# Kernel optimization log

Hardware: AMD Instinct MI355X
Metric: run time of the kernel (lower is better)

The kernel has to match this reference:

```python
import jax, jax.numpy as jnp
from jax import lax

D_MODEL = 2048
BATCH = 1
SEQ = 16384
DEPTH = 1

HEAD_DIM = 128
ROPE_THETA = 10000.0
Q_BLOCK = 128
LN_EPS = 1e-5
DEEPNORM_ALPHA = (2 * DEPTH) ** 0.25
DEEPNORM_BETA = (8 * DEPTH) ** -0.25
FFN_HIDDEN = 256 * ((8 * D_MODEL // 3 + 255) // 256)

NSA_HEADS = 8
NSA_KV_GROUPS = 2
NSA_HPG = NSA_HEADS // NSA_KV_GROUPS
CMP_BLOCK = 32
CMP_STRIDE = 16
CMP_HIDDEN = 2 * HEAD_DIM
SEL_BLOCK = 64
SEL_TOPK = 16
WIN = 512

DIL_PATTERNS = ((128, 1), (512, 4), (2048, 16))
N_DIL = len(DIL_PATTERNS)
DIL_HPG = 4
DIL_HEADS = N_DIL * DIL_HPG

NSA_Q_W = NSA_HEADS * HEAD_DIM
NSA_KV_W = NSA_KV_GROUPS * HEAD_DIM
NSA_GATE_W = NSA_HEADS * 3
DIL_W = DIL_HEADS * HEAD_DIM
IN_SIZES = (NSA_Q_W, NSA_KV_W, NSA_KV_W, NSA_KV_W, NSA_KV_W, NSA_KV_W, NSA_KV_W, NSA_GATE_W,
            DIL_W, DIL_W, DIL_W, D_MODEL, D_MODEL)
IN_WIDTH = sum(IN_SIZES)
BRANCH_A_W = NSA_HEADS * HEAD_DIM
BRANCH_B_W = DIL_HPG * HEAD_DIM


def _layer_norm(x, g, b):
    xf = x.astype(jnp.float32)
    mu = jnp.mean(xf, -1, keepdims=True)
    var = jnp.mean(jnp.square(xf - mu), -1, keepdims=True)
    y = (xf - mu) * lax.rsqrt(var + LN_EPS) * g.astype(jnp.float32) + b.astype(jnp.float32)
    return y.astype(x.dtype)


def _swiglu(x, w_gate, w_up, w_down):
    return (jax.nn.silu(x @ w_gate) * (x @ w_up)) @ w_down


def _rope(x):
    s = x.shape[-2]
    inv = ROPE_THETA ** (-jnp.arange(0, HEAD_DIM, 2, dtype=jnp.float32) / HEAD_DIM)
    ang = jnp.arange(s, dtype=jnp.float32)[:, None] * inv[None, :]
    cos, sin = jnp.cos(ang), jnp.sin(ang)
    x1, x2 = jnp.split(x.astype(jnp.float32), 2, axis=-1)
    return jnp.concatenate([x1 * cos - x2 * sin, x2 * cos + x1 * sin], -1).astype(x.dtype)


def _masked_softmax(s, mask):
    s = jnp.where(mask, s, -jnp.inf)
    m = jnp.max(s, -1, keepdims=True)
    m = jnp.where(jnp.isfinite(m), m, 0.0)
    e = jnp.exp(s - m)
    d = jnp.sum(e, -1, keepdims=True)
    return e / jnp.where(d > 0, d, 1.0)


def _compress(t, pos, w1, w2):
    s = t.shape[2]
    n_cmp = (s - CMP_BLOCK) // CMP_STRIDE + 1
    idx = jnp.arange(n_cmp)[:, None] * CMP_STRIDE + jnp.arange(CMP_BLOCK)[None, :]
    blk = t[:, :, idx] + pos.astype(t.dtype)
    blk = blk.reshape(blk.shape[:3] + (CMP_BLOCK * HEAD_DIM,))
    return jax.nn.gelu(blk @ w1) @ w2


def _nsa(q, k_cmp, v_cmp, k_slc, v_slc, k_win, v_win, gate_logits,
         ck_pos, ck_w1, ck_w2, cv_pos, cv_w1, cv_w2):
    b, _, s, _ = q.shape
    G, HPG, dh = NSA_KV_GROUPS, NSA_HPG, HEAD_DIM
    scale = dh ** -0.5
    q_plain = q.reshape(b, G, HPG, s, dh)
    q_rot = _rope(q).reshape(b, G, HPG, s, dh)
    kc = _compress(k_cmp, ck_pos, ck_w1, ck_w2)
    vc = _compress(v_cmp, cv_pos, cv_w1, cv_w2)
    n_cmp = kc.shape[2]
    n_sel = s // SEL_BLOCK
    top = min(SEL_TOPK, n_sel)
    cmp_end = jnp.arange(n_cmp) * CMP_STRIDE + CMP_BLOCK - 1
    c0 = jnp.arange(n_cmp) * CMP_STRIDE
    s0 = jnp.arange(n_sel) * SEL_BLOCK
    overlap = jnp.clip(jnp.minimum(c0[:, None] + CMP_BLOCK, s0[None, :] + SEL_BLOCK)
                       - jnp.maximum(c0[:, None], s0[None, :]), 0)
    cmp_to_sel = overlap.astype(jnp.float32) / CMP_STRIDE
    ks = _rope(k_slc).reshape(b, G, n_sel, SEL_BLOCK, dh)
    vs = v_slc.reshape(b, G, n_sel, SEL_BLOCK, dh)
    pad = ((0, 0), (0, 0), (WIN, 0), (0, 0))
    kw = jnp.pad(_rope(k_win), pad)
    vw = jnp.pad(v_win, pad)
    gates = jax.nn.sigmoid(gate_logits.astype(jnp.float32)).reshape(b, s, G, HPG, 3).transpose(0, 2, 3, 1, 4)
    bi = jnp.arange(b)[:, None, None, None]
    gi = jnp.arange(G)[None, :, None, None]
    blk_id = jnp.arange(n_sel)

    def block(i):
        start = i * Q_BLOCK
        t = start + jnp.arange(Q_BLOCK)
        qc = lax.dynamic_slice_in_dim(q_plain, start, Q_BLOCK, axis=3)
        qr = lax.dynamic_slice_in_dim(q_rot, start, Q_BLOCK, axis=3)
        sc = jnp.einsum('bghqd,bgnd->bghqn', qc, kc).astype(jnp.float32) * scale
        pc = _masked_softmax(sc, cmp_end[None, :] <= t[:, None])
        o_cmp = jnp.einsum('bghqn,bgnd->bghqd', pc.astype(vc.dtype), vc)
        imp = jnp.einsum('bghqn,nj->bgqj', pc, cmp_to_sel)
        cur = t // SEL_BLOCK
        valid = blk_id[None, :] <= cur[:, None]
        forced = (blk_id[None, :] == 0) | (blk_id[None, :] == cur[:, None]) | (blk_id[None, :] == cur[:, None] - 1)
        imp = jnp.where(valid, jnp.where(forced, jnp.inf, imp), -jnp.inf)
        _, top_idx = lax.top_k(imp, top)
        k_sel = ks[bi, gi, top_idx].reshape(b, G, Q_BLOCK, top * SEL_BLOCK, dh)
        v_sel = vs[bi, gi, top_idx].reshape(b, G, Q_BLOCK, top * SEL_BLOCK, dh)
        kpos = (top_idx[..., None] * SEL_BLOCK + jnp.arange(SEL_BLOCK)).reshape(b, G, Q_BLOCK, top * SEL_BLOCK)
        sel_mask = kpos <= t[:, None]
        ssl = jnp.einsum('bghqd,bgqkd->bghqk', qr, k_sel).astype(jnp.float32) * scale
        ps = _masked_softmax(ssl, sel_mask[:, :, None])
        o_slc = jnp.einsum('bghqk,bgqkd->bghqd', ps.astype(v_sel.dtype), v_sel)
        kwb = lax.dynamic_slice_in_dim(kw, start, Q_BLOCK + WIN, axis=2)
        vwb = lax.dynamic_slice_in_dim(vw, start, Q_BLOCK + WIN, axis=2)
        wpos = start - WIN + jnp.arange(Q_BLOCK + WIN)
        wmask = (wpos[None, :] >= 0) & (wpos[None, :] <= t[:, None]) & (wpos[None, :] > t[:, None] - WIN)
        sw = jnp.einsum('bghqd,bgkd->bghqk', qr, kwb).astype(jnp.float32) * scale
        pw = _masked_softmax(sw, wmask)
        o_win = jnp.einsum('bghqk,bgkd->bghqd', pw.astype(vwb.dtype), vwb)
        g = lax.dynamic_slice_in_dim(gates, start, Q_BLOCK, axis=3)
        o = g[..., 0:1] * o_cmp + g[..., 1:2] * o_slc + g[..., 2:3] * o_win
        return o.astype(q.dtype)

    out = lax.map(block, jnp.arange(s // Q_BLOCK))
    return out.transpose(1, 0, 4, 2, 3, 5).reshape(b, s, NSA_HEADS * dh)


def _dilated(q, k, v):
    b, _, s, dh = q.shape
    scale = dh ** -0.5
    qg = q.reshape(b, N_DIL, DIL_HPG, s, dh)
    kg = k.reshape(b, N_DIL, DIL_HPG, s, dh)
    vg = v.reshape(b, N_DIL, DIL_HPG, s, dh)

    def block(i):
        start = i * Q_BLOCK
        t = start + jnp.arange(Q_BLOCK)
        qb = lax.dynamic_slice_in_dim(qg, start, Q_BLOCK, axis=3)
        outs, lses = [], []
        for gidx, (win, dil) in enumerate(DIL_PATTERNS):
            n_keys = win // dil + 1
            kpos = t[:, None] - dil * jnp.arange(n_keys)[None, :]
            idx = jnp.maximum(kpos, 0)
            kk = kg[:, gidx][:, :, idx]
            vv = vg[:, gidx][:, :, idx]
            sc = jnp.einsum('bhqd,bhqkd->bhqk', qb[:, gidx], kk).astype(jnp.float32) * scale
            sc = jnp.where(kpos >= 0, sc, -jnp.inf)
            lse = jax.nn.logsumexp(sc, axis=-1)
            p = jnp.exp(sc - lse[..., None])
            outs.append(jnp.einsum('bhqk,bhqkd->bhqd', p.astype(vv.dtype), vv).astype(jnp.float32))
            lses.append(lse)
        w = jax.nn.softmax(jnp.stack(lses), axis=0)
        o = jnp.sum(w[..., None] * jnp.stack(outs), axis=0)
        return o.astype(q.dtype)

    out = lax.map(block, jnp.arange(s // Q_BLOCK))
    return out.transpose(1, 0, 3, 2, 4).reshape(b, s, DIL_HPG * dh)


def _mixer(h, w_in, ck_pos, ck_w1, ck_w2, cv_pos, cv_w1, cv_w2, w_branch_a, w_branch_b, w_o):
    b, s, _ = h.shape
    proj = h @ w_in
    points, acc = [], 0
    for size in IN_SIZES[:-1]:
        acc += size
        points.append(acc)
    (q_a, kc, vc, ksl, vsl, kwn, vwn, g_nsa, q_b, k_b, v_b, g_a, g_b) = jnp.split(proj, points, axis=-1)

    def heads(t, n):
        return t.reshape(b, s, n, HEAD_DIM).transpose(0, 2, 1, 3)

    y_a = _nsa(heads(q_a, NSA_HEADS), heads(kc, NSA_KV_GROUPS), heads(vc, NSA_KV_GROUPS),
               heads(ksl, NSA_KV_GROUPS), heads(vsl, NSA_KV_GROUPS), heads(kwn, NSA_KV_GROUPS),
               heads(vwn, NSA_KV_GROUPS), g_nsa, ck_pos, ck_w1, ck_w2, cv_pos, cv_w1, cv_w2) @ w_branch_a
    y_b = _dilated(_rope(heads(q_b, DIL_HEADS)), _rope(heads(k_b, DIL_HEADS)), heads(v_b, DIL_HEADS)) @ w_branch_b
    merged = jax.nn.sigmoid(g_a) * y_a + jax.nn.sigmoid(g_b) * y_b
    return merged @ w_o


def setup_inputs(seed: int = 0) -> dict:
    key = jax.random.key(seed)
    ks = jax.random.split(key, 26)
    L = DEPTH

    def nrm(k, shape, scale):
        return jax.random.normal(k, shape, jnp.float32) * scale

    def gain(k):
        return 1.0 + nrm(k, (L, D_MODEL), 0.02)

    return {
        "x": nrm(ks[0], (BATCH, SEQ, D_MODEL), 1.0),
        "ffn1_w_gate": nrm(ks[1], (L, D_MODEL, FFN_HIDDEN), D_MODEL ** -0.5),
        "ffn1_w_up": nrm(ks[2], (L, D_MODEL, FFN_HIDDEN), D_MODEL ** -0.5),
        "ffn1_w_down": nrm(ks[3], (L, FFN_HIDDEN, D_MODEL), DEEPNORM_BETA * FFN_HIDDEN ** -0.5),
        "ln_ffn1_g": gain(ks[4]),
        "ln_ffn1_b": nrm(ks[5], (L, D_MODEL), 0.02),
        "w_in": nrm(ks[6], (L, D_MODEL, IN_WIDTH), D_MODEL ** -0.5),
        "cmp_k_pos": nrm(ks[7], (L, CMP_BLOCK, HEAD_DIM), 0.1),
        "cmp_k_w1": nrm(ks[8], (L, CMP_BLOCK * HEAD_DIM, CMP_HIDDEN), (CMP_BLOCK * HEAD_DIM) ** -0.5),
        "cmp_k_w2": nrm(ks[9], (L, CMP_HIDDEN, HEAD_DIM), CMP_HIDDEN ** -0.5),
        "cmp_v_pos": nrm(ks[10], (L, CMP_BLOCK, HEAD_DIM), 0.1),
        "cmp_v_w1": nrm(ks[11], (L, CMP_BLOCK * HEAD_DIM, CMP_HIDDEN), (CMP_BLOCK * HEAD_DIM) ** -0.5),
        "cmp_v_w2": nrm(ks[12], (L, CMP_HIDDEN, HEAD_DIM), CMP_HIDDEN ** -0.5),
        "w_branch_a": nrm(ks[13], (L, BRANCH_A_W, D_MODEL), BRANCH_A_W ** -0.5),
        "w_branch_b": nrm(ks[14], (L, BRANCH_B_W, D_MODEL), BRANCH_B_W ** -0.5),
        "w_o": nrm(ks[15], (L, D_MODEL, D_MODEL), DEEPNORM_BETA * D_MODEL ** -0.5),
        "ln_mix_g": gain(ks[16]),
        "ln_mix_b": nrm(ks[17], (L, D_MODEL), 0.02),
        "ffn2_w_gate": nrm(ks[18], (L, D_MODEL, FFN_HIDDEN), D_MODEL ** -0.5),
        "ffn2_w_up": nrm(ks[19], (L, D_MODEL, FFN_HIDDEN), D_MODEL ** -0.5),
        "ffn2_w_down": nrm(ks[20], (L, FFN_HIDDEN, D_MODEL), DEEPNORM_BETA * FFN_HIDDEN ** -0.5),
        "ln_ffn2_g": gain(ks[21]),
        "ln_ffn2_b": nrm(ks[22], (L, D_MODEL), 0.02),
    }
# ... rest of the reference not shown
```

## Files before the change

kernel.hip:

```cpp
#include <hip/hip_runtime.h>
#include <hip/hip_cooperative_groups.h>
#include <cstdio>
#include <cstdint>
#include <cmath>
namespace cg = cooperative_groups;

#define LAS __attribute__((address_space(3)))
typedef unsigned short bf16_t;
typedef short bf16x8 __attribute__((ext_vector_type(8)));
typedef short s16x4 __attribute__((ext_vector_type(4)));
typedef float f32x4 __attribute__((ext_vector_type(4)));
typedef float f32x2 __attribute__((ext_vector_type(2)));
typedef unsigned u32x4 __attribute__((ext_vector_type(4)));
typedef unsigned u32x2 __attribute__((ext_vector_type(2)));

constexpr int S = 16384, DM = 2048, FF = 5632, NGU = 2 * FF, NWIN = 11520, WIN_SRC = 11288, PLD = 6144, NOLD = 1536;
constexpr float ALPHA = 1.189207115002721f;
constexpr float LN_EPS = 1e-5f;
constexpr float SL2 = 0.08838834764831845f * 1.4426950408889634f;
constexpr int PC_QA = 0, PC_KC = 1024, PC_VC = 1280, PC_QB = 1536, PC_KB = 3072, PC_VB = 4608;
constexpr size_t MiB = 1u << 20;
constexpr size_t WS_WAB = 1 * MiB, WS_WO = 13 * MiB, WS_CW1K = 21 * MiB, WS_CW1V = 23 * MiB, WS_CW2K = 25 * MiB, WS_CW2V = 25 * MiB + 65536, WS_CBIAS = 25 * MiB + 131072;
constexpr size_t WS_KC = 26 * MiB, WS_VC = 26 * MiB + 524288, WS_GN = 27 * MiB;
constexpr size_t WS_HF = 32 * MiB, WS_HB = 160 * MiB, WS_BIG = 224 * MiB;
constexpr size_t WS_GU = WS_BIG, WS_DN = WS_BIG + 44 * MiB, WS_ACT = WS_BIG + 66 * MiB;
constexpr size_t WS_PROJ = WS_BIG, WS_KSLF = WS_BIG + 192 * MiB, WS_VSLF = WS_BIG + 200 * MiB, WS_KWNF = WS_BIG + 208 * MiB, WS_VWNF = WS_BIG + 216 * MiB, WS_ROPE = WS_BIG + 224 * MiB;
constexpr size_t WS_WIN = 466 * MiB, WS_NSAOUT = 466 * MiB, WS_END = 514 * MiB;

constexpr int VROW = 288, VBUF_BYTES = 32 * VROW;
constexpr int IMP_LD = 260;
constexpr int OUT_OFF = VBUF_BYTES + 4 * IMP_LD * 4 + 256 + 512;
constexpr int WAVE_LDS = OUT_OFF + 4096;
constexpr int LDS_BYTES = 147456;
static_assert(8 * WAVE_LDS + 16 <= LDS_BYTES && 131072 <= LDS_BYTES, "LDS map");

typedef __bf16 bf16x2_t __attribute__((ext_vector_type(2)));
__device__ __forceinline__ unsigned cvt_pk_bf16(float lo, float hi) { f32x2 v = {lo, hi}; bf16x2_t b = __builtin_convertvector(v, bf16x2_t); return __builtin_bit_cast(unsigned, b); }
__device__ __forceinline__ float bf2f(unsigned short b) { return __uint_as_float(((unsigned)b) << 16); }
__device__ __forceinline__ float bflo(unsigned w) { return __uint_as_float(w << 16); }
__device__ __forceinline__ float bfhi(unsigned w) { return __uint_as_float(w & 0xffff0000u); }
__device__ __forceinline__ float fsigmoid(float x) { return __builtin_amdgcn_rcpf(1.f + __expf(-x)); }
__device__ __forceinline__ float wave_sum(float v) {
#pragma unroll
    for (int o = 1; o < 64; o <<= 1) v += __shfl_xor(v, o);
    return v;
}
__device__ __forceinline__ u32x4 pack8(const f32x4 a, const f32x4 b) { u32x4 w; w.x = cvt_pk_bf16(a[0], a[1]); w.y = cvt_pk_bf16(a[2], a[3]); w.z = cvt_pk_bf16(b[0], b[1]); w.w = cvt_pk_bf16(b[2], b[3]); return w; }

namespace pg8 {
constexpr int BM = 256, BK = 64, HALF = 128, HTB = HALF * BK * 2, STAGE_BYTES = 8 * HTB, NXCD = 8, WGM = 8;
__host__ __device__ __forceinline__ int lds_byte(int r, int c) { const int st = (r >> 4) * 2 + (c >> 5), rr = r & 15, cc = c & 31, ob = rr * 64 + cc * 2; return st * 1024 + (ob ^ (((ob >> 9) & 1) << 5)); }
__host__ __device__ __forceinline__ void stage_rc(int b, int& R, int& C) { const int st = b / 1024, sb = b % 1024, swz = sb ^ (((sb >> 9) & 1) << 5); R = (st >> 1) * 16 + swz / 64; C = (st & 1) * 32 + (swz % 64) / 2; }
__host__ __device__ __forceinline__ int perm32(int rho) { const int n = rho >> 4, i = rho & 15; return 8 * (i >> 2) + 4 * n + (i & 3); }
struct Unit { int pm, pn; };
struct Gemm { const bf16_t* A; const bf16_t* Bt; int M, N, K, lda, ldb; };
struct StaticOrder {
    int nM, nN, nwg, G, c;
    __device__ void init(int M, int N, int G_, int c_) { nM = M / BM; nN = N / BM; nwg = nM * nN; G = G_; c = c_; }
    __device__ bool next(int i, Unit& u) const {
        const long L = (long)i * G + c; if (L >= nwg) return false;
        int wgid = (int)L; { const int q = nwg / NXCD, r = nwg % NXCD, xcd = wgid % NXCD, off = wgid / NXCD; wgid = (xcd < r ? xcd * (q + 1) : r * (q + 1) + (xcd - r) * q) + off; }
        const int nig = WGM * nN, gid = wgid / nig, fm = gid * WGM, gsz = (nM - fm) < WGM ? (nM - fm) : WGM;
        u.pm = fm + ((wgid % nig) % gsz); u.pn = (wgid % nig) / gsz; return true;
    }
};
typedef f32x4 Acc[2][2][4][2];

template <class Epi>
__device__ __forceinline__ void gemm_phase(LAS unsigned char* lds, const Gemm g, const StaticOrder& S_, const Epi& E, const int tid) {
    const int wid = __builtin_amdgcn_readfirstlane(tid >> 6), lane = tid & 63, wr = wid >> 2, wc = wid & 3, fr = lane & 15, fq = lane >> 4;
    const int K = g.K, nt = K / BK;
    unsigned voffA[2], voffB[2];
#pragma unroll
    for (int i = 0; i < 2; ++i) { int R, C; stage_rc(tid * 16 + i * 8192, R, C); const int Rb = Epi::PERM ? ((R & ~31) + perm32(R & 31)) : R;
        voffA[i] = (unsigned)(R * g.lda + C) * 2u; voffB[i] = (unsigned)(Rb * g.ldb + C) * 2u; }
    const size_t kstep = (size_t)(BK * 2);
    const size_t hstepA = (size_t)HALF * g.lda * 2, hstepB = (size_t)HALF * g.ldb * 2;
    const size_t tstepA = 2 * hstepA, tstepB = 2 * hstepB;
    const unsigned ldsw = (unsigned)wid * 1024u;
    const int aoff = lds_byte(wr * 64 + fr, fq * 8), boff = lds_byte(wc * 32 + fr, fq * 8);
#define PG8_SA(b, h) (((b) * 2 + (h)) * HTB)
#define PG8_SB(b, h) ((4 + (b) * 2 + (h)) * HTB)
#define PG8_STAGE(bufoff, gbase, voff) do { _Pragma("unroll") for (int _i = 0; _i < 2; ++_i) \
        __builtin_amdgcn_global_load_lds((const unsigned*)((const char*)(gbase) + (voff)[_i]), (LAS unsigned*)(lds + (bufoff) + ldsw + _i * 8192), 16, 0, 0); } while (0)
#define PG8_LDA(dst, b, h) do { _Pragma("unroll") for (int m = 0; m < 4; ++m) _Pragma("unroll") for (int k = 0; k < 2; ++k) dst[m][k] = *(const LAS bf16x8*)(lds + PG8_SA(b, h) + aoff + m * 2048 + k * 1024); } while (0)
#define PG8_LDB(dst, b, h) do { _Pragma("unroll") for (int n = 0; n < 2; ++n) _Pragma("unroll") for (int k = 0; k < 2; ++k) dst[n][k] = *(const LAS bf16x8*)(lds + PG8_SB(b, h) + boff + n * 2048 + k * 1024); } while (0)
#define PG8_MMA(ai, bj, At, Bt) do { __builtin_amdgcn_s_setprio(1); _Pragma("unroll") for (int m = 0; m < 4; ++m) _Pragma("unroll") for (int n = 0; n < 2; ++n) _Pragma("unroll") for (int k = 0; k < 2; ++k) \
        acc[ai][bj][m][n] = __builtin_amdgcn_mfma_f32_16x16x32_bf16(Bt[n][k], At[m][k], acc[ai][bj][m][n], 0, 0, 0); __builtin_amdgcn_s_setprio(0); } while (0)
#define PG8_WAIT_V(n) asm volatile("s_waitcnt vmcnt(" #n ")" ::: "memory")
#define PG8_WAIT_L(n) asm volatile("s_waitcnt lgkmcnt(" #n ")" ::: "memory")
#define PG8_BAR __builtin_amdgcn_s_barrier()
#define PG8_SCHED __builtin_amdgcn_sched_barrier(0)
    Unit cur, nxt; int ui = 0;
    if (!S_.next(0, cur)) return;
    Acc acc;
#pragma unroll
    for (int a = 0; a < 2; ++a)
#pragma unroll
// ... 50 lines not shown
#undef PG8_MMA
#undef PG8_WAIT_V
#undef PG8_WAIT_L
#undef PG8_BAR
#undef PG8_SCHED
}
}

struct EpiSwiglu {
    static constexpr bool PERM = true;
    bf16_t* O;
    __device__ __forceinline__ void operator()(const pg8::Acc& acc, const pg8::Unit& u, int wr, int wc, int fr, int fq) const {
        const int row0 = u.pm * 256 + wr * 64 + fr, col0 = u.pn * 128 + wc * 32 + 8 * fq;
#pragma unroll
        for (int ai = 0; ai < 2; ++ai)
#pragma unroll
            for (int m = 0; m < 4; ++m) {
                f32x4 v[2];
#pragma unroll
                for (int n = 0; n < 2; ++n)
#pragma unroll
                    for (int e = 0; e < 4; ++e) { const float gt = acc[ai][0][m][n][e], up = acc[ai][1][m][n][e]; v[n][e] = gt * fsigmoid(gt) * up; }
                *(u32x4*)(O + (size_t)(row0 + ai * 128 + m * 16) * FF + col0) = pack8(v[0], v[1]);
            }
    }
};
struct EpiResF32 {
    static constexpr bool PERM = false;
    const float* res; float* out; float a, b;
    __device__ __forceinline__ void operator()(const pg8::Acc& acc, const pg8::Unit& u, int wr, int wc, int fr, int fq) const {
        const int row0 = u.pm * 256 + wr * 64 + fr, col0 = u.pn * 256 + wc * 32 + 4 * fq;
#pragma unroll
        for (int ai = 0; ai < 2; ++ai)
#pragma unroll
            for (int m = 0; m < 4; ++m) {
                const size_t off = (size_t)(row0 + ai * 128 + m * 16) * DM + col0;
#pragma unroll
                for (int bj = 0; bj < 2; ++bj)
#pragma unroll
                    for (int n = 0; n < 2; ++n) { const f32x4 r = *(const f32x4*)(res + off + bj * 128 + n * 16); *(f32x4*)(out + off + bj * 128 + n * 16) = r * a + acc[ai][bj][m][n] * b; }
            }
    }
};
struct EpiWin {
    static constexpr bool PERM = true;
    bf16_t* proj; bf16_t* sigg; bf16_t* gn; const float* cs; bf16_t* kslf;
    __device__ __forceinline__ void operator()(const pg8::Acc& acc, const pg8::Unit& u, int wr, int wc, int fr, int fq) const {
        const int tile = u.pn, row0 = u.pm * 256 + wr * 64 + fr, cw = wc * 32 + 8 * fq;
        if (tile < 28) {
            const bool rope = (tile == 6) | (tile == 8) | (tile >= 10 && tile < 22);
            const int dcol = (tile < 6 ? tile : tile - 4) * 256;
            if (!rope) {
                if (tile == 7 || tile == 9) {
                    bf16_t* VF = kslf + (tile == 7 ? (size_t)4 << 20 : (size_t)12 << 20);
#pragma unroll
                    for (int ai = 0; ai < 2; ++ai)
#pragma unroll
                        for (int m = 0; m < 4; ++m) {
                            const int row = row0 + ai * 128 + m * 16, kp = row & 31;
                            const size_t rbase = (size_t)(row >> 5) * 4096 + (size_t)(((kp >> 2) & 3) * 16) * 8 + 4 * (kp >> 4) + (kp & 3);
#pragma unroll
                            for (int bj = 0; bj < 2; ++bj) {
                                const u32x4 w = pack8(acc[ai][bj][m][0], acc[ai][bj][m][1]);
                                bf16_t* vb = VF + (size_t)bj * 512 * 4096 + rbase + (size_t)(cw >> 4) * 512 + (size_t)(cw & 15) * 8;
                                vb[0] = (bf16_t)(w.x & 0xffffu); vb[8] = (bf16_t)(w.x >> 16); vb[16] = (bf16_t)(w.y & 0xffffu); vb[24] = (bf16_t)(w.y >> 16);
                                vb[32] = (bf16_t)(w.z & 0xffffu); vb[40] = (bf16_t)(w.z >> 16); vb[48] = (bf16_t)(w.w & 0xffffu); vb[56] = (bf16_t)(w.w >> 16);
                            }
                        }
                } else {
#pragma unroll
                    for (int ai = 0; ai < 2; ++ai)
#pragma unroll
                        for (int m = 0; m < 4; ++m)
#pragma unroll
                            for (int bj = 0; bj < 2; ++bj)
                                *(u32x4*)(proj + (size_t)(row0 + ai * 128 + m * 16) * PLD + dcol + bj * 128 + cw) = pack8(acc[ai][bj][m][0], acc[ai][bj][m][1]);
                }
            } else {
                const int head = cw >> 6, d = cw & 63;
                const bool frag = (tile == 6) | (tile == 8);
                bf16_t* KF = kslf + (tile == 6 ? (size_t)0 : (size_t)8 << 20); const float* sn = cs + (size_t)S * 64;
#pragma unroll
                for (int ai = 0; ai < 2; ++ai)
#pragma unroll
                    for (int m = 0; m < 4; ++m) {
                        const int row = row0 + ai * 128 + m * 16;
                        f32x4 o1[2], o2[2];
#pragma unroll
                        for (int n = 0; n < 2; ++n) {
                            const f32x4 c = *(const f32x4*)(cs + (size_t)row * 64 + d + 4 * n), sv = *(const f32x4*)(sn + (size_t)row * 64 + d + 4 * n);
                            const f32x4 x1 = acc[ai][0][m][n], x2 = acc[ai][1][m][n];
                            o1[n] = x1 * c - x2 * sv; o2[n] = x2 * c + x1 * sv;
                        }
                        if (frag) {
                            bf16_t* kb = KF + ((size_t)head * 1024 + (row >> 4)) * 2048 + (size_t)(d >> 5) * 512 + (size_t)(((d >> 3) & 3) * 16 + (row & 15)) * 8;
                            *(u32x4*)kb = pack8(o1[0], o1[1]); *(u32x4*)(kb + 1024) = pack8(o2[0], o2[1]);
                        } else {
                            bf16_t* p = proj + (size_t)row * PLD + dcol + head * 128 + d;
                            *(u32x4*)p = pack8(o1[0], o1[1]); *(u32x4*)(p + 64) = pack8(o2[0], o2[1]);
                        }
                        if (m & 1) asm volatile("" ::: "memory");
                    }
            }
        } else if (tile < 44) {
#pragma unroll
            for (int ai = 0; ai < 2; ++ai)
#pragma unroll
                for (int m = 0; m < 4; ++m)
#pragma unroll
                    for (int bj = 0; bj < 2; ++bj) {
                        f32x4 v[2];
#pragma unroll
                        for (int n = 0; n < 2; ++n)
#pragma unroll
                            for (int e = 0; e < 4; ++e) v[n][e] = fsigmoid(acc[ai][bj][m][n][e]);
                        *(u32x4*)(sigg + (size_t)(row0 + ai * 128 + m * 16) * 4096 + (tile - 28) * 256 + bj * 128 + cw) = pack8(v[0], v[1]);
                    }
        } else {
            if (wc == 0) {
#pragma unroll
                for (int ai = 0; ai < 2; ++ai)
#pragma unroll
                    for (int m = 0; m < 4; ++m) {
                        f32x4 v[2];
#pragma unroll
                        for (int n = 0; n < 2; ++n)
#pragma unroll
                            for (int e = 0; e < 4; ++e) v[n][e] = fsigmoid(acc[ai][0][m][n][e]);
                        *(u32x4*)(gn + (size_t)(row0 + ai * 128 + m * 16) * 32 + cw) = pack8(v[0], v[1]);
                    }
            }
        }
    }
};
template <bool FIRST> struct EpiGate {
    static constexpr bool PERM = true;
    const bf16_t* sg; bf16_t* O;
    __device__ __forceinline__ void operator()(const pg8::Acc& acc, const pg8::Unit& u, int wr, int wc, int fr, int fq) const {
        const int row0 = u.pm * 256 + wr * 64 + fr, col0 = u.pn * 256 + wc * 32 + 8 * fq;
#pragma unroll
        for (int ai = 0; ai < 2; ++ai)
#pragma unroll
            for (int m = 0; m < 4; ++m)
#pragma unroll
                for (int bj = 0; bj < 2; ++bj) {
                    const int row = row0 + ai * 128 + m * 16, col = col0 + bj * 128;
                    const u32x4 gv = *(const u32x4*)(sg + (size_t)row * 4096 + col);
                    u32x4 pv = (u32x4){0u, 0u, 0u, 0u}; if (!FIRST) pv = *(const u32x4*)(O + (size_t)row * DM + col);
                    f32x4 v[2];
// ... 189 lines not shown
        for (int T = 0; T < 2; ++T)
#pragma unroll
            for (int s2 = 0; s2 < 4; ++s2) sa[T] = __builtin_amdgcn_mfma_f32_16x16x32_bf16(kf[T][s2], qf[s2], sa[T], 0, 0, 0);
        const int dnext = desc(i + 1 < n ? i + 1 : i);
        { const int pn = SLC ? (dnext & 0xfffff) : dnext; const bf16_t* kp = KF + ((size_t)(pn >> 4) * 256 + lane) * 8;
#pragma unroll
          for (int T = 0; T < 2; ++T)
#pragma unroll
              for (int s2 = 0; s2 < 4; ++s2) kf[T][s2] = *(const bf16x8*)(kp + (T * 4 + s2) * 512); }
        float sc[8]; bool vd[8]; float mx = -1e30f;
#pragma unroll
        for (int T = 0; T < 2; ++T)
#pragma unroll
            for (int r = 0; r < 4; ++r) { const int p = pos0 + 16 * T + 4 * kq + r; const bool v = (p >= lo) & (p <= hi); const float x = sa[T][r] * SL2;
                sc[4 * T + r] = x; vd[4 * T + r] = v; mx = v ? fmaxf(mx, x) : mx; }
        float p[8];
        if (MODE == 2) {
            const int l16 = lane & 15;
#pragma unroll
            for (int j = 0; j < 8; ++j) p[j] = vd[j] ? __builtin_amdgcn_exp2f(sc[j] - st.m) * st.l : 0.f;
#pragma unroll
            for (int T = 0; T < 2; ++T) {
                float x = 2.f * (p[4 * T] + p[4 * T + 1] + p[4 * T + 2]) + p[4 * T + 3], y = p[4 * T + 3];
                x += __shfl_xor(x, 1); x += __shfl_xor(x, 2); y += __shfl_xor(y, 1); y += __shfl_xor(y, 2);
                if ((l16 & 3) == 0) { const int a = (pos0 >> 2) + 4 * T + kq; LAS float* ip = imp + (l16 >> 2) * IMP_LD + a;
                    ip[0] += x;
                    asm volatile("s_waitcnt lgkmcnt(0)" ::: "memory");
                    ip[1] += y; }
                asm volatile("s_waitcnt lgkmcnt(0)" ::: "memory");
            }
        } else {
            if (__builtin_amdgcn_ballot_w64(mx > st.m + 40.f) != 0ull) {
                mx = fmaxf(mx, __shfl_xor(mx, 16)); mx = fmaxf(mx, __shfl_xor(mx, 32));
                const float mn = fmaxf(st.m, mx), alpha = __builtin_amdgcn_exp2f(st.m - mn); st.m = mn; st.l *= alpha;
                if (MODE == 0) {
#pragma unroll
                    for (int j = 0; j < 8; ++j) st.o[j] = st.o[j] * alpha;
                }
            }
            float ps = 0.f;
#pragma unroll
            for (int j = 0; j < 8; ++j) { p[j] = vd[j] ? __builtin_amdgcn_exp2f(sc[j] - st.m) : 0.f; ps += p[j]; }
            st.l += ps;
        }
        if (MODE != 1) {
            u32x4 pw; pw.x = cvt_pk_bf16(p[0], p[1]); pw.y = cvt_pk_bf16(p[2], p[3]); pw.z = cvt_pk_bf16(p[4], p[5]); pw.w = cvt_pk_bf16(p[6], p[7]);
            const bf16x8 pf = __builtin_bit_cast(bf16x8, pw);
#pragma unroll
            for (int db = 0; db < 8; ++db) st.o[db] = __builtin_amdgcn_mfma_f32_16x16x32_bf16(vf[db], pf, st.o[db], 0, 0, 0);
        }
        dcur = dnext;
    }
}
__device__ __forceinline__ float quad_total(float v) { v += __shfl_xor(v, 16); v += __shfl_xor(v, 32); return v; }

__device__ __forceinline__ void dilated_unit(int unit, const bf16_t* proj, bf16_t* nsaout, LAS unsigned char* vbuf, int lane) {
    const int l16 = lane & 15, kq = lane >> 4;
    const int hg = unit & 3, r16 = (unit >> 2) & 15, ut = unit >> 6;
    const int t0 = r16 + 256 * ut, tc = t0 + 16 * l16;
    AState st; astate_init(st);
#pragma unroll 1
    for (int pt = 0; pt < 3; ++pt) {
        const int d = pt == 0 ? 1 : (pt == 1 ? 4 : 16), head = 4 * pt + hg;
        const bf16_t* qrow = proj + (size_t)tc * PLD + PC_QB + head * 128 + 8 * kq;
        bf16x8 qf[4];
#pragma unroll
        for (int s = 0; s < 4; ++s) qf[s] = *(const bf16x8*)(qrow + 32 * s);
        const int nk = 129 + 240 / d, nsteps = (nk + 31) >> 5;
        const int lo = tc - 128 * d < 0 ? 0 : tc - 128 * d, hi = tc;
        const int base = t0 - 128 * d;
        const int i0 = base < 0 ? (-base + d - 1) / (32 * d) : 0;
        auto desc = [&](int i) { return base + 32 * d * (i0 + i); };
        attn_run<0, false>(qf, proj + PC_KB + head * 128, proj + PC_VB + head * 128, PLD, d, S - 1, desc, nsteps - i0, lo, hi, 0, st, vbuf, lane);
    }
    const float lt = quad_total(st.l), inv = lt > 0.f ? 1.f / lt : 0.f;
    bf16_t* op = nsaout + (size_t)tc * NOLD + 1024 + hg * 128 + 4 * kq;
#pragma unroll
    for (int db = 0; db < 8; ++db) { const f32x4 o = st.o[db] * inv; u32x2 w; w.x = cvt_pk_bf16(o[0], o[1]); w.y = cvt_pk_bf16(o[2], o[3]); *(u32x2*)(op + 16 * db) = w; }
}

__device__ __forceinline__ void compress_unit(int unit, const bf16_t* proj, const bf16_t* w1t, const bf16_t* w2t, const float* bias, bf16_t* outc, LAS unsigned char* scr, int lane) {
    const int l16 = lane & 15, kq = lane >> 4;
    const int rt = unit & 63, g = (unit >> 6) & 1, kv = unit >> 7;
    const bf16_t* raw = proj + (kv ? PC_VC : PC_KC) + 128 * g;
    const int n = 16 * rt + l16;
    f32x4 acc[16];
#pragma unroll
    for (int i = 0; i < 16; ++i) acc[i] = (f32x4){0.f, 0.f, 0.f, 0.f};
#pragma unroll 2
    for (int s = 0; s < 128; ++s) {
        const int tok = clampi(16 * n + (s >> 2), 0, S - 1);
        const bf16x8 af = *(const bf16x8*)(raw + (size_t)tok * PLD + (s & 3) * 32 + 8 * kq);
#pragma unroll
        for (int ct = 0; ct < 16; ++ct) { const bf16x8 bfr = *(const bf16x8*)(w1t + (size_t)(16 * ct + l16) * 4096 + 32 * s + 8 * kq);
            acc[ct] = __builtin_amdgcn_mfma_f32_16x16x32_bf16(af, bfr, acc[ct], 0, 0, 0); }
    }
#pragma unroll
    for (int ct = 0; ct < 16; ++ct) { const float bb = bias[16 * ct + l16];
#pragma unroll
        for (int r = 0; r < 4; ++r) { const float x = acc[ct][r] + bb; const float u2 = 1.5957691216f * (x + 0.044715f * x * x * x); const float gl = x * fsigmoid(u2);
            *(LAS bf16_t*)(scr + (4 * kq + r) * 528 + (16 * ct + l16) * 2) = (bf16_t)(cvt_pk_bf16(gl, 0.f) & 0xffffu); } }
    asm volatile("s_waitcnt lgkmcnt(0)" ::: "memory");
    f32x4 o2[8];
#pragma unroll
    for (int i = 0; i < 8; ++i) o2[i] = (f32x4){0.f, 0.f, 0.f, 0.f};
#pragma unroll
// ... 25 lines not shown
    LAS u32x2* outl = (LAS u32x2*)(wl + OUT_OFF) + lane;
    for (int i = lane; i < 4 * IMP_LD; i += 64) imp[i] = 0.f;
    const int hic = (tc - 31) >> 4;
    const int nkmax = ((t0 + 3 - 31) >> 4) + 1, nsc = nkmax > 0 ? (nkmax + 31) >> 5 : 0;
    unsigned long long coff = (unsigned long long)g * 1024 * 128; asm volatile("" : "+s"(coff));
    const bf16_t* kcg = kc + coff; const bf16_t* vcg = vc + coff;
    AState st; astate_init(st);
    { auto desc = [&](int i) { return 32 * i; };
      attn_run_frag<1, false>(qf, kcg, vcg, desc, nsc, 0, hic, 0, st, lane);
      { const float lt = quad_total(st.l); st.l = lt > 0.f ? 1.f / lt : 0.f; }
      asm volatile("s_waitcnt lgkmcnt(0)" ::: "memory");
      attn_run_frag<2, false>(qf, kcg, vcg, desc, nsc, 0, hic, 0, st, lane, imp); }
    const float g0 = bf2f(gn[(size_t)tc * 32 + head * 3 + 0]);
#pragma unroll
    for (int i = 0; i < 8; ++i) { const f32x4 o = st.o[i] * g0; u32x2 w; w.x = cvt_pk_bf16(o[0], o[1]); w.y = cvt_pk_bf16(o[2], o[3]); outl[64 * i] = w; }
    asm volatile("s_waitcnt lgkmcnt(0)" ::: "memory");
#pragma unroll
    for (int s2 = 0; s2 < 2; ++s2) {
        const int d = 32 * s2 + 8 * kq; f32x4 c[2], sv[2];
        c[0] = *(const f32x4*)(cs + (size_t)tc * 64 + d); c[1] = *(const f32x4*)(cs + (size_t)tc * 64 + d + 4);
        sv[0] = *(const f32x4*)(sn + (size_t)tc * 64 + d); sv[1] = *(const f32x4*)(sn + (size_t)tc * 64 + d + 4);
        float o1[8], o2[8];
#pragma unroll
        for (int j = 0; j < 8; ++j) { const float x1 = bf2f((unsigned short)qf[s2][j]), x2 = bf2f((unsigned short)qf[s2 + 2][j]), cc = c[j >> 2][j & 3], ss = sv[j >> 2][j & 3];
            o1[j] = x1 * cc - x2 * ss; o2[j] = x2 * cc + x1 * ss; }
        u32x4 w1, w2; w1.x = cvt_pk_bf16(o1[0], o1[1]); w1.y = cvt_pk_bf16(o1[2], o1[3]); w1.z = cvt_pk_bf16(o1[4], o1[5]); w1.w = cvt_pk_bf16(o1[6], o1[7]);
        w2.x = cvt_pk_bf16(o2[0], o2[1]); w2.y = cvt_pk_bf16(o2[2], o2[3]); w2.z = cvt_pk_bf16(o2[4], o2[5]); w2.w = cvt_pk_bf16(o2[6], o2[7]);
        qf[s2] = __builtin_bit_cast(bf16x8, w1); qf[s2 + 2] = __builtin_bit_cast(bf16x8, w2);
    }
    unsigned key[4][4];
#pragma unroll
    for (int q = 0; q < 4; ++q) { const int cur = (t0 + q) >> 6; const f32x4 v = *(const LAS f32x4*)(imp + q * IMP_LD + 4 * lane);
#pragma unroll
        for (int i = 0; i < 4; ++i) { const int j = 4 * lane + i; const bool valid = j <= cur, forced = (j == 0) | (j == cur) | (j == cur - 1);
            const unsigned kb = forced ? 0xffffffu : ((__float_as_uint(fmaxf(v[i], 0.f)) >> 8) + 1u);
            key[q][i] = valid ? ((kb << 8) | (unsigned)(255 - j)) : 0u; } }
#pragma unroll 1
    for (int r = 0; r < 16; ++r) {
        unsigned mx[4];
#pragma unroll
        for (int q = 0; q < 4; ++q) { unsigned a = key[q][0] > key[q][1] ? key[q][0] : key[q][1], b = key[q][2] > key[q][3] ? key[q][2] : key[q][3]; mx[q] = a > b ? a : b; }
#pragma unroll
        for (int o = 1; o < 64; o <<= 1)
#pragma unroll
            for (int q = 0; q < 4; ++q) { const unsigned other = (unsigned)__shfl_xor((int)mx[q], o); mx[q] = other > mx[q] ? other : mx[q]; }
#pragma unroll
        for (int q = 0; q < 4; ++q) {
#pragma unroll
            for (int i = 0; i < 4; ++i) if (key[q][i] == mx[q]) key[q][i] = 0u;
            if (lane == 0) sel[q * 16 + r] = mx[q] ? (int)(255u - (mx[q] & 255u)) : -1;
        }
    }
    asm volatile("s_waitcnt lgkmcnt(0)" ::: "memory");
    LAS int* list = (LAS int*)(wl + VBUF_BYTES + 4 * IMP_LD * 4 + 256);
    int nslc;
    { const int b = sel[lane], q = lane >> 4, cur0 = t0 >> 6;
      const bool forced = (b == 0) | (b == cur0) | (b == cur0 - 1);
      const bool valid = (b >= 0) & !(forced & (q > 0)); const unsigned long long mask = __ballot(valid);
      const int idx = __popcll(mask & ((1ull << lane) - 1ull)); nslc = 2 * __popcll(mask);
      if (valid) { const int qc = forced ? 4 : q; list[2 * idx] = (64 * b) | (qc << 20); list[2 * idx + 1] = (64 * b + 32) | (qc << 20); } }
    asm volatile("s_waitcnt lgkmcnt(0)" ::: "memory");
    astate_init(st);
    { auto desc = [&](int i) { return __builtin_amdgcn_readfirstlane(list[i]); };
      unsigned long long goff = (unsigned long long)g * S * 128; asm volatile("" : "+s"(goff));
      attn_run_frag<0, true>(qf, kslf + goff, vslf + goff, desc, nslc, 0, tc, qi, st, lane); }
    { const float g1 = bf2f(gn[(size_t)tc * 32 + head * 3 + 1]); const float lt = quad_total(st.l), inv = (lt > 0.f ? 1.f / lt : 0.f) * g1;
#pragma unroll
        for (int i = 0; i < 8; ++i) { const f32x4 o = st.o[i] * inv; u32x2 w = outl[64 * i]; w.x = cvt_pk_bf16(bflo(w.x) + o[0], bfhi(w.x) + o[1]); w.y = cvt_pk_bf16(bflo(w.y) + o[2], bfhi(w.y) + o[3]); outl[64 * i] = w; } }
    astate_init(st);
    { const int lo = tc - 511 < 0 ? 0 : tc - 511; const int first = t0 < 511 ? 0 : (t0 - 511) >> 5, last = (t0 + 3) >> 5;
      auto desc = [&](int i) { return 32 * (first + i); };
      unsigned long long goff = (unsigned long long)g * S * 128; asm volatile("" : "+s"(goff));
      attn_run_frag<0, false>(qf, kwnf + goff, vwnf + goff, desc, last - first + 1, lo, tc, 0, st, lane); }
    { const float g2 = bf2f(gn[(size_t)tc * 32 + head * 3 + 2]); const float lt = quad_total(st.l), inv = (lt > 0.f ? 1.f / lt : 0.f) * g2;
#pragma unroll
        for (int i = 0; i < 8; ++i) { const f32x4 o = st.o[i] * inv; u32x2 w = outl[64 * i]; w.x = cvt_pk_bf16(bflo(w.x) + o[0], bfhi(w.x) + o[1]); w.y = cvt_pk_bf16(bflo(w.y) + o[2], bfhi(w.y) + o[3]); outl[64 * i] = w; } }
    bf16_t* op = nsaout + (size_t)tc * NOLD + head * 128 + 4 * kq;
#pragma unroll
    for (int db = 0; db < 8; ++db) *(u32x2*)(op + 16 * db) = outl[64 * db];
}


#define XB_TMO      128
#define XB_XCNT(j)  (256  + 64 * (j))
#define XB_XSUB(j)  (1280 + 64 * (j))
#define XB_XGEN(j)  (2304 + 64 * (j))
#define XB_TOP      3328
#define XB_TOPGEN   3392
#define XCD_BAR_WORDS 3456
#define XB_SPIN_CAP (1u << 18)
__device__ __forceinline__ unsigned xb_ld(unsigned* p)              { return __hip_atomic_load(p, __ATOMIC_RELAXED, __HIP_MEMORY_SCOPE_AGENT); }
__device__ __forceinline__ unsigned xb_add(unsigned* p, unsigned v) { return __hip_atomic_fetch_add(p, v, __ATOMIC_RELAXED, __HIP_MEMORY_SCOPE_AGENT); }
__device__ __forceinline__ unsigned xb_xcc_id() { return (unsigned)__builtin_amdgcn_s_getreg((3 << 11) | 20) & 0xFu; }
#define XB_SPIN(cond, bar) do { unsigned _sp = 0; while (cond) { __builtin_amdgcn_s_sleep(1); \
    if ((++_sp & 255u) == 0u) { if (xb_ld(&(bar)[XB_TMO])) break; if (_sp > XB_SPIN_CAP) { atomicAdd(&(bar)[XB_TMO], 1u); break; } } } } while (0)
struct XcdBarrier { unsigned* bar; unsigned x; volatile LAS unsigned* st; };
__device__ __forceinline__ XcdBarrier xcd_barrier_post(unsigned* bar, volatile LAS unsigned* st) {
    XcdBarrier b; b.bar = bar; b.x = xb_xcc_id(); b.st = st;
    if (threadIdx.x == 0) (void)xb_add(&bar[XB_XCNT(b.x)], 1u);
    return b;
}
__device__ __forceinline__ void xcd_barrier_complete(unsigned* bar, unsigned x, unsigned& nloc, unsigned& nx) {
    const unsigned G = gridDim.x * gridDim.y * gridDim.z;
    unsigned sum, cnt, mine, sp = 0u;
    for (;;) {
        sum = 0u; cnt = 0u; mine = 0u;
#pragma unroll
        for (unsigned j = 0; j < 16; ++j) { const unsigned c = xb_ld(&bar[XB_XCNT(j)]); sum += c; cnt += (c > 0u) ? 1u : 0u; mine = (j == x) ? c : mine; }
        if (sum == G) break;
        __builtin_amdgcn_s_sleep(1);
        if ((++sp & 255u) == 0u) { if (xb_ld(&bar[XB_TMO])) break; if (sp > XB_SPIN_CAP) { atomicAdd(&bar[XB_TMO], 1u); break; } }
    }
    nloc = mine > 0u ? mine : 1u; nx = cnt > 0u ? cnt : 1u;
}
__device__ __forceinline__ void xcd_barrier(const XcdBarrier& b, const int tid) {
    asm volatile("s_waitcnt vmcnt(0)" ::: "memory");
    __syncthreads();
    if (tid == 0) {
        unsigned* bar = b.bar;
        __builtin_amdgcn_s_waitcnt(0);
        unsigned nloc = b.st[0], nx = b.st[1];
        if (nloc == 0u) { xcd_barrier_complete(bar, b.x, nloc, nx); b.st[0] = nloc; b.st[1] = nx; }
        const unsigned old = xb_add(&bar[XB_XSUB(b.x)], 1u);
        const unsigned gen = old / nloc;
        if (old + 1u == (gen + 1u) * nloc) {
            __builtin_amdgcn_fence(__ATOMIC_RELEASE, "agent");
// ... 141 lines not shown
```

Baseline: 4.349 ms.

## Store NSA selected/window K and V in FP8 and use FP8 MFMA attention

The projection epilogue now writes the RoPE'd K and the V fragments for the NSA selection and sliding-window branches as FP8 (e4m3) instead of bf16, halving their footprint. A new attn_run_frag8 loop runs both QK^T and PV through FP8 16x16x32 MFMAs. Q is converted to FP8 in registers, and the softmax probabilities are offset by +4 in exponent before FP8 packing to keep them in range. This cuts memory traffic and MFMA work for the two NSA attention passes, at the cost of lower numerical precision that could push the output past tolerance.

```diff
diff --git a/kernel.hip b/kernel.hip
--- a/kernel.hip
+++ b/kernel.hip
@@ -44,6 +44,13 @@
 #pragma unroll
     for (int o = 1; o < 64; o <<= 1) v += __shfl_xor(v, o);
     return v;
+}
+typedef long i64_t;
+__device__ __forceinline__ u32x2 pack8_fp8(const f32x4 a, const f32x4 b) {
+    unsigned lo = 0u, hi = 0u;
+    lo = __builtin_amdgcn_cvt_pk_fp8_f32(a[0], a[1], lo, false); lo = __builtin_amdgcn_cvt_pk_fp8_f32(a[2], a[3], lo, true);
+    hi = __builtin_amdgcn_cvt_pk_fp8_f32(b[0], b[1], hi, false); hi = __builtin_amdgcn_cvt_pk_fp8_f32(b[2], b[3], hi, true);
+    return (u32x2){lo, hi};
 }
 __device__ __forceinline__ u32x4 pack8(const f32x4 a, const f32x4 b) { u32x4 w; w.x = cvt_pk_bf16(a[0], a[1]); w.y = cvt_pk_bf16(a[2], a[3]); w.z = cvt_pk_bf16(b[0], b[1]); w.w = cvt_pk_bf16(b[2], b[3]); return w; }
 
@@ -200,7 +207,7 @@
             const int dcol = (tile < 6 ? tile : tile - 4) * 256;
             if (!rope) {
                 if (tile == 7 || tile == 9) {
-                    bf16_t* VF = kslf + (tile == 7 ? (size_t)4 << 20 : (size_t)12 << 20);
+                    unsigned char* VF = (unsigned char*)kslf + (tile == 7 ? (size_t)8 << 20 : (size_t)24 << 20);
 #pragma unroll
                     for (int ai = 0; ai < 2; ++ai)
 #pragma unroll
@@ -209,10 +216,10 @@
                             const size_t rbase = (size_t)(row >> 5) * 4096 + (size_t)(((kp >> 2) & 3) * 16) * 8 + 4 * (kp >> 4) + (kp & 3);
 #pragma unroll
                             for (int bj = 0; bj < 2; ++bj) {
-                                const u32x4 w = pack8(acc[ai][bj][m][0], acc[ai][bj][m][1]);
-                                bf16_t* vb = VF + (size_t)bj * 512 * 4096 + rbase + (size_t)(cw >> 4) * 512 + (size_t)(cw & 15) * 8;
-                                vb[0] = (bf16_t)(w.x & 0xffffu); vb[8] = (bf16_t)(w.x >> 16); vb[16] = (bf16_t)(w.y & 0xffffu); vb[24] = (bf16_t)(w.y >> 16);
-                                vb[32] = (bf16_t)(w.z & 0xffffu); vb[40] = (bf16_t)(w.z >> 16); vb[48] = (bf16_t)(w.w & 0xffffu); vb[56] = (bf16_t)(w.w >> 16);
+                                const u32x2 w = pack8_fp8(acc[ai][bj][m][0], acc[ai][bj][m][1]);
+                                unsigned char* vb = VF + (size_t)bj * 512 * 4096 + rbase + (size_t)(cw >> 4) * 512 + (size_t)(cw & 15) * 8;
+                                vb[0] = (unsigned char)(w.x & 0xffu); vb[8] = (unsigned char)((w.x >> 8) & 0xffu); vb[16] = (unsigned char)((w.x >> 16) & 0xffu); vb[24] = (unsigned char)(w.x >> 24);
+                                vb[32] = (unsigned char)(w.y & 0xffu); vb[40] = (unsigned char)((w.y >> 8) & 0xffu); vb[48] = (unsigned char)((w.y >> 16) & 0xffu); vb[56] = (unsigned char)(w.y >> 24);
                             }
                         }
                 } else {
@@ -227,7 +234,7 @@
             } else {
                 const int head = cw >> 6, d = cw & 63;
                 const bool frag = (tile == 6) | (tile == 8);
-                bf16_t* KF = kslf + (tile == 6 ? (size_t)0 : (size_t)8 << 20); const float* sn = cs + (size_t)S * 64;
+                unsigned char* KF = (unsigned char*)kslf + (tile == 6 ? (size_t)0 : (size_t)16 << 20); const float* sn = cs + (size_t)S * 64;
 #pragma unroll
                 for (int ai = 0; ai < 2; ++ai)
 #pragma unroll
@@ -241,8 +248,8 @@
                             o1[n] = x1 * c - x2 * sv; o2[n] = x2 * c + x1 * sv;
                         }
                         if (frag) {
-                            bf16_t* kb = KF + ((size_t)head * 1024 + (row >> 4)) * 2048 + (size_t)(d >> 5) * 512 + (size_t)(((d >> 3) & 3) * 16 + (row & 15)) * 8;
-                            *(u32x4*)kb = pack8(o1[0], o1[1]); *(u32x4*)(kb + 1024) = pack8(o2[0], o2[1]);
+                            unsigned char* kb = KF + ((size_t)head * 1024 + (row >> 4)) * 2048 + (size_t)(d >> 5) * 512 + (size_t)(((d >> 3) & 3) * 16 + (row & 15)) * 8;
+                            *(u32x2*)kb = pack8_fp8(o1[0], o1[1]); *(u32x2*)(kb + 1024) = pack8_fp8(o2[0], o2[1]);
                         } else {
                             bf16_t* p = proj + (size_t)row * PLD + dcol + head * 128 + d;
                             *(u32x4*)p = pack8(o1[0], o1[1]); *(u32x4*)(p + 64) = pack8(o2[0], o2[1]);
@@ -538,6 +545,60 @@
         dcur = dnext;
     }
 }
+template <bool SLC, class Desc>
+__device__ __forceinline__ void attn_run_frag8(const i64_t (&qf)[4], const unsigned char* __restrict__ KF, const unsigned char* __restrict__ VF, const Desc& desc, int n,
+                                               int lo_in, int hi, int qi, AState& st, int lane) {
+    if (n <= 0) return;
+    const int kq = lane >> 4;
+    i64_t kf[2][4];
+    int dcur = desc(0);
+    { const int pos0 = SLC ? (dcur & 0xfffff) : dcur; const unsigned char* kp = KF + ((size_t)(pos0 >> 4) * 256 + lane) * 8;
+#pragma unroll
+      for (int T = 0; T < 2; ++T)
+#pragma unroll
+          for (int s2 = 0; s2 < 4; ++s2) kf[T][s2] = *(const i64_t*)(kp + (T * 4 + s2) * 512); }
+#pragma unroll 1
+    for (int i = 0; i < n; ++i) {
+        const int pos0 = SLC ? (dcur & 0xfffff) : dcur;
+        const int lo = SLC ? ((((dcur >> 20) == qi) | ((dcur >> 20) == 4)) ? 0 : (1 << 30)) : lo_in;
+        i64_t vf[8];
+        { const unsigned char* vp = VF + ((size_t)(pos0 >> 5) * 512 + lane) * 8;
+#pragma unroll
+          for (int db = 0; db < 8; ++db) vf[db] = *(const i64_t*)(vp + db * 512); }
+        f32x4 sa[2] = {(f32x4){0.f, 0.f, 0.f, 0.f}, (f32x4){0.f, 0.f, 0.f, 0.f}};
+#pragma unroll
+        for (int T = 0; T < 2; ++T)
+#pragma unroll
+            for (int s2 = 0; s2 < 4; ++s2) sa[T] = __builtin_amdgcn_mfma_f32_16x16x32_fp8_fp8(kf[T][s2], qf[s2], sa[T], 0, 0, 0);
+        const int dnext = desc(i + 1 < n ? i + 1 : i);
+        { const int pn = SLC ? (dnext & 0xfffff) : dnext; const unsigned char* kp = KF + ((size_t)(pn >> 4) * 256 + lane) * 8;
+#pragma unroll
+          for (int T = 0; T < 2; ++T)
+#pragma unroll
+              for (int s2 = 0; s2 < 4; ++s2) kf[T][s2] = *(const i64_t*)(kp + (T * 4 + s2) * 512); }
+        float sc[8]; bool vd[8]; float mx = -1e30f;
+#pragma unroll
+        for (int T = 0; T < 2; ++T)
+#pragma unroll
+            for (int r = 0; r < 4; ++r) { const int p = pos0 + 16 * T + 4 * kq + r; const bool v = (p >= lo) & (p <= hi); const float x = sa[T][r] * SL2;
+                sc[4 * T + r] = x; vd[4 * T + r] = v; mx = v ? fmaxf(mx, x) : mx; }
+        if (__builtin_amdgcn_ballot_w64(mx > st.m + 4.f) != 0ull) {
+            mx = fmaxf(mx, __shfl_xor(mx, 16)); mx = fmaxf(mx, __shfl_xor(mx, 32));
+            const float mn = fmaxf(st.m, mx), alpha = __builtin_amdgcn_exp2f(st.m - mn); st.m = mn; st.l *= alpha;
+#pragma unroll
+            for (int j = 0; j < 8; ++j) st.o[j] = st.o[j] * alpha;
+        }
+        f32x4 pa, pb; float ps = 0.f;
+#pragma unroll
+        for (int j = 0; j < 4; ++j) { pa[j] = vd[j] ? __builtin_amdgcn_exp2f(sc[j] - st.m + 4.f) : 0.f; pb[j] = vd[4 + j] ? __builtin_amdgcn_exp2f(sc[4 + j] - st.m + 4.f) : 0.f; ps += pa[j] + pb[j]; }
+        st.l += ps;
+        const u32x2 pw = pack8_fp8(pa, pb);
+        const i64_t pf = __builtin_bit_cast(i64_t, pw);
+#pragma unroll
+        for (int db = 0; db < 8; ++db) st.o[db] = __builtin_amdgcn_mfma_f32_16x16x32_fp8_fp8(vf[db], pf, st.o[db], 0, 0, 0);
+        dcur = dnext;
+    }
+}
 __device__ __forceinline__ float quad_total(float v) { v += __shfl_xor(v, 16); v += __shfl_xor(v, 32); return v; }
 
 __device__ __forceinline__ void dilated_unit(int unit, const bf16_t* proj, bf16_t* nsaout, LAS unsigned char* vbuf, int lane) {
@@ -669,6 +730,12 @@
         }
     }
     asm volatile("s_waitcnt lgkmcnt(0)" ::: "memory");
+    i64_t q8[4];
+#pragma unroll
+    for (int s2 = 0; s2 < 4; ++s2) { f32x4 a, b;
+#pragma unroll
+        for (int j = 0; j < 4; ++j) { a[j] = bf2f((unsigned short)qf[s2][j]); b[j] = bf2f((unsigned short)qf[s2][4 + j]); }
+        q8[s2] = __builtin_bit_cast(i64_t, pack8_fp8(a, b)); }
     LAS int* list = (LAS int*)(wl + VBUF_BYTES + 4 * IMP_LD * 4 + 256);
     int nslc;
     { const int b = sel[lane], q = lane >> 4, cur0 = t0 >> 6;
@@ -680,7 +747,7 @@
     astate_init(st);
     { auto desc = [&](int i) { return __builtin_amdgcn_readfirstlane(list[i]); };
       unsigned long long goff = (unsigned long long)g * S * 128; asm volatile("" : "+s"(goff));
-      attn_run_frag<0, true>(qf, kslf + goff, vslf + goff, desc, nslc, 0, tc, qi, st, lane); }
+      attn_run_frag8<true>(q8, (const unsigned char*)kslf + goff, (const unsigned char*)kslf + ((size_t)8 << 20) + goff, desc, nslc, 0, tc, qi, st, lane); }
     { const float g1 = bf2f(gn[(size_t)tc * 32 + head * 3 + 1]); const float lt = quad_total(st.l), inv = (lt > 0.f ? 1.f / lt : 0.f) * g1;
 #pragma unroll
         for (int i = 0; i < 8; ++i) { const f32x4 o = st.o[i] * inv; u32x2 w = outl[64 * i]; w.x = cvt_pk_bf16(bflo(w.x) + o[0], bfhi(w.x) + o[1]); w.y = cvt_pk_bf16(bflo(w.y) + o[2], bfhi(w.y) + o[3]); outl[64 * i] = w; } }
@@ -688,7 +755,7 @@
     { const int lo = tc - 511 < 0 ? 0 : tc - 511; const int first = t0 < 511 ? 0 : (t0 - 511) >> 5, last = (t0 + 3) >> 5;
       auto desc = [&](int i) { return 32 * (first + i); };
       unsigned long long goff = (unsigned long long)g * S * 128; asm volatile("" : "+s"(goff));
-      attn_run_frag<0, false>(qf, kwnf + goff, vwnf + goff, desc, last - first + 1, lo, tc, 0, st, lane); }
+      attn_run_frag8<false>(q8, (const unsigned char*)kslf + ((size_t)16 << 20) + goff, (const unsigned char*)kslf + ((size_t)24 << 20) + goff, desc, last - first + 1, lo, tc, 0, st, lane); }
     { const float g2 = bf2f(gn[(size_t)tc * 32 + head * 3 + 2]); const float lt = quad_total(st.l), inv = (lt > 0.f ? 1.f / lt : 0.f) * g2;
 #pragma unroll
         for (int i = 0; i < 8; ++i) { const f32x4 o = st.o[i] * inv; u32x2 w = outl[64 * i]; w.x = cvt_pk_bf16(bflo(w.x) + o[0], bfhi(w.x) + o[1]); w.y = cvt_pk_bf16(bflo(w.y) + o[2], bfhi(w.y) + o[3]); outl[64 * i] = w; } }
```

After: 4.262 ms. 1.02x faster.
